# Kernel tuning notes

Measured on AMD Instinct MI355X. Metric: run time of the kernel, lower is better.

The kernel has to match this reference:

```python
"""One bidirectional hybrid encoder layer with post-norm DeepNorm residuals.

Sub-layer 1 (token mixing, Griffin-style parallel gated branches on the same input x):
  a single combined input projection produces
    [dilated sliding-window attention q|k|v (12 heads in 3 dilation groups) |
     differential attention q|k|v (4 heads) | per-channel gate logits (2 x D_MODEL)];
  each branch output (512 wide) is projected to D_MODEL, the two are merged by
  per-channel sigmoid gates, then one output projection.
Sub-layer 2: expert-choice routed SwiGLU experts (each sequence is its own routing set).
Residuals: x <- LayerNorm(ALPHA * x + sublayer(x)).

Inputs: x (BATCH, SEQ, D_MODEL) float32; per-layer weights with a leading DEPTH axis.
Output: (BATCH, SEQ, D_MODEL).
"""
import math
import jax
import jax.numpy as jnp
from jax import lax

D_MODEL = 2048
BATCH = 4
SEQ = 4096
DEPTH = 1

HEAD_DIM = 128
DIL_GROUPS = ((128, 1), (512, 4), (2048, 16))
DIL_HEADS_PER_GROUP = 4
N_DIL_HEADS = len(DIL_GROUPS) * DIL_HEADS_PER_GROUP
N_DIFF_HEADS = 4
DIFF_DIM = HEAD_DIM // 2
BRANCH_WIDTH = DIL_HEADS_PER_GROUP * HEAD_DIM
N_BRANCHES = 2
ROPE_THETA = 500000.0
ROPE_FRACTION = 4
N_EXPERTS = 16
EXPERT_FF = 2048
EC_CAPACITY = 2
LN_EPS = 1e-5
DIFF_NORM_EPS = 1e-5
Q_BLOCK = 128
ALPHA = (2 * DEPTH) ** 0.25
BETA = (8 * DEPTH) ** -0.25
NEG_INF = -1e30

A_QKV = N_DIL_HEADS * HEAD_DIM
B_QK = N_DIFF_HEADS * 2 * DIFF_DIM
B_V = N_DIFF_HEADS * HEAD_DIM
GATE_COLS = N_BRANCHES * D_MODEL


def _normal(key, shape, scale):
    return jax.random.normal(key, shape, jnp.float32) * scale


def layer_norm(x, g, b):
    x32 = x.astype(jnp.float32)
    mu = jnp.mean(x32, axis=-1, keepdims=True)
    var = jnp.mean(jnp.square(x32 - mu), axis=-1, keepdims=True)
    y = (x32 - mu) * lax.rsqrt(var + LN_EPS) * g.astype(jnp.float32) + b.astype(jnp.float32)
    return y.astype(x.dtype)


def rope_partial(x, pos):
    """Rotary (half-split form) on the first dh/ROPE_FRACTION dims of the last axis.
    x: (B, S, ..., dh); pos: (S,) int."""
    dh = x.shape[-1]
    rot = dh // ROPE_FRACTION
    half = rot // 2
    inv_freq = ROPE_THETA ** (-2.0 * jnp.arange(half, dtype=jnp.float32) / rot)
    ang = pos.astype(jnp.float32)[:, None] * inv_freq[None, :]
    shape = (1, pos.shape[0]) + (1,) * (x.ndim - 3) + (half,)
    cos = jnp.cos(ang).reshape(shape).astype(x.dtype)
    sin = jnp.sin(ang).reshape(shape).astype(x.dtype)
    x1 = x[..., :half]
    x2 = x[..., half:rot]
    return jnp.concatenate([x1 * cos - x2 * sin, x2 * cos + x1 * sin, x[..., rot:]], axis=-1)


def band_attention(q, k, v, half):
    """Banded bidirectional attention: query i sees keys j with |i - j| <= half.
    q, k, v: (B, N, L, dh). Returns out (B, N, L, dh) and log-sum-exp (B, N, L) float32."""
    b_, n_, L, dh = q.shape
    qb = half
    nb = -(-L // qb)
    Lp = nb * qb
    qp = jnp.pad(q, ((0, 0), (0, 0), (0, Lp - L), (0, 0)))
    kv_pad = ((0, 0), (0, 0), (half, Lp - L + half), (0, 0))
    kp = jnp.pad(k, kv_pad)
    vp = jnp.pad(v, kv_pad)
    kb = qb + 2 * half
    idx = (jnp.arange(nb) * qb)[:, None] + jnp.arange(kb)[None, :]
    k_blk = kp[:, :, idx]
    v_blk = vp[:, :, idx]
    q_blk = qp.reshape(b_, n_, nb, qb, dh)
    s = jnp.einsum('bniqd,bnikd->bniqk', q_blk, k_blk).astype(jnp.float32) * (dh ** -0.5)
    qpos = (jnp.arange(nb) * qb)[:, None] + jnp.arange(qb)[None, :]
    kpos = (idx - half)[:, None, :]
    valid = (jnp.abs(qpos[:, :, None] - kpos) <= half) & (kpos >= 0) & (kpos < L)
    s = jnp.where(valid, s, NEG_INF)
    m = jnp.max(s, axis=-1, keepdims=True)
    p = jnp.exp(s - m)
    den = jnp.sum(p, axis=-1, keepdims=True)
    o = jnp.einsum('bniqk,bnikd->bniqd', (p / den).astype(v.dtype), v_blk)
    lse = (m + jnp.log(den))[..., 0]
    o = o.reshape(b_, n_, Lp, dh)[:, :, :L]
    lse = lse.reshape(b_, n_, Lp)[:, :, :L]
    return o, lse


def dilated_attention(q, k, v):
    """LongNet-style mixture of dilations, bidirectional.
    q, k, v: (B, S, G, H, dh) with rotary already applied; group g uses DIL_GROUPS[g].
    Keys are gathered by stride (phase-interleaved subsequences), attended in a band of
    window/(2*dilation) strided steps on each side, and head h of every group is
    combined across groups weighted by its softmax denominator. Returns (B, S, H, dh)."""
    b_, S, _, H, dh = q.shape
    outs, lses = [], []
    for g, (window, r) in enumerate(DIL_GROUPS):
        L = S // r

        def to_strided(t):
            return t.reshape(b_, L, r, H, dh).transpose(0, 3, 2, 1, 4).reshape(b_, H * r, L, dh)

        o, lse = band_attention(to_strided(q[:, :, g]), to_strided(k[:, :, g]),
                                to_strided(v[:, :, g]), window // (2 * r))
        outs.append(o.reshape(b_, H, r, L, dh).transpose(0, 3, 2, 1, 4).reshape(b_, S, H, dh))
        lses.append(lse.reshape(b_, H, r, L).transpose(0, 3, 2, 1).reshape(b_, S, H))
    o = jnp.stack(outs, axis=2)
    w = jax.nn.softmax(jnp.stack(lses, axis=2), axis=2)
    return jnp.sum(o * w[..., None].astype(o.dtype), axis=2)


def diff_attention(q, k, v, lam, norm_w, lambda_init):
    """Bidirectional differential attention, swept over Q_BLOCK-query blocks.
    q, k: (B, S, H, 2, dc) rotary applied; v: (B, S, H, dv). Returns (B, S, H, dv)."""
    b_, S, H, _, dc = q.shape
    dv = v.shape[-1]
    nb = S // Q_BLOCK
    kt = k.transpose(0, 2, 3, 1, 4)
    vt = v.transpose(0, 2, 1, 3)
    q_blocks = q.transpose(0, 2, 3, 1, 4).reshape(b_, H, 2, nb, Q_BLOCK, dc).transpose(3, 0, 1, 2, 4, 5)
    scale = dc ** -0.5

    def one_block(qb):
        s = jnp.einsum('bhcqd,bhckd->bhcqk', qb, kt).astype(jnp.float32) * scale
        p = jax.nn.softmax(s, axis=-1)
        a = p[:, :, 0] - lam * p[:, :, 1]
        return jnp.einsum('bhqk,bhkd->bhqd', a.astype(vt.dtype), vt)

    o = lax.map(one_block, q_blocks)
    o = o.transpose(1, 0, 3, 2, 4).reshape(b_, S, H, dv)
    o32 = o.astype(jnp.float32)
    o32 = o32 * lax.rsqrt(jnp.mean(jnp.square(o32), axis=-1, keepdims=True) + DIFF_NORM_EPS)
    o32 = o32 * norm_w.astype(jnp.float32) * (1.0 - lambda_init)
    return o32.astype(v.dtype)


def expert_choice_ffn(x, w_router, w_gate, w_up, w_down):
    """Expert-choice routing; each sequence is its own routing set.
    x: (B, S, D). Each expert picks its top-C tokens of the sequence by affinity."""
    b_, S, D = x.shape
    cap = EC_CAPACITY * S // N_EXPERTS
    aff = jax.nn.softmax(jnp.einsum('bsd,de->bse', x, w_router).astype(jnp.float32), axis=-1)
    gates, idx = lax.top_k(aff.transpose(0, 2, 1), cap)
    xin = jax.vmap(lambda xb, ib: xb[ib])(x, idx)
    h = jax.nn.silu(jnp.einsum('becd,edf->becf', xin, w_gate)) * jnp.einsum('becd,edf->becf', xin, w_up)
    out = jnp.einsum('becf,efd->becd', h, w_down) * gates[..., None].astype(x.dtype)
    y = jax.vmap(lambda ib, ob: jnp.zeros((S, D), x.dtype).at[ib.reshape(-1)].add(ob.reshape(-1, D)))(idx, out)
    return y


def setup_inputs(seed: int = 0) -> dict:
    key = jax.random.key(seed)
    ks = jax.random.split(key, 20)
    d_sc = D_MODEL ** -0.5
    x = _normal(ks[0], (BATCH, SEQ, D_MODEL), 1.0)
    w_in = jnp.concatenate([
        _normal(ks[1], (DEPTH, D_MODEL, 2 * A_QKV), d_sc),
        _normal(ks[2], (DEPTH, D_MODEL, A_QKV), d_sc * BETA),
        _normal(ks[3], (DEPTH, D_MODEL, 2 * B_QK), d_sc),
        _normal(ks[4], (DEPTH, D_MODEL, B_V), d_sc * BETA),
        _normal(ks[5], (DEPTH, D_MODEL, GATE_COLS), d_sc),
    ], axis=-1)
    lambda_q1 = _normal(ks[6], (DEPTH, DIFF_DIM), 0.1)
    lambda_k1 = _normal(ks[7], (DEPTH, DIFF_DIM), 0.1)
    lambda_q2 = _normal(ks[8], (DEPTH, DIFF_DIM), 0.1)
    lambda_k2 = _normal(ks[9], (DEPTH, DIFF_DIM), 0.1)
    diff_norm_w = 1.0 + _normal(ks[10], (DEPTH, HEAD_DIM), 0.01)
    w_branch = _normal(ks[11], (DEPTH, N_BRANCHES, BRANCH_WIDTH, D_MODEL), BRANCH_WIDTH ** -0.5 * BETA)
    w_out = _normal(ks[12], (DEPTH, D_MODEL, D_MODEL), d_sc * BETA)
    ln1_g = 1.0 + _normal(ks[13], (DEPTH, D_MODEL), 0.01)
    ln1_b = _normal(ks[14], (DEPTH, D_MODEL), 0.01)
    w_router = _normal(ks[15], (DEPTH, D_MODEL, N_EXPERTS), d_sc)
    w_gate = _normal(ks[16], (DEPTH, N_EXPERTS, D_MODEL, EXPERT_FF), d_sc * BETA)
    w_up = _normal(ks[17], (DEPTH, N_EXPERTS, D_MODEL, EXPERT_FF), d_sc * BETA)
    w_down = _normal(ks[18], (DEPTH, N_EXPERTS, EXPERT_FF, D_MODEL), EXPERT_FF ** -0.5 * BETA)
    k_ln2g, k_ln2b = jax.random.split(ks[19])
    ln2_g = 1.0 + _normal(k_ln2g, (DEPTH, D_MODEL), 0.01)
    ln2_b = _normal(k_ln2b, (DEPTH, D_MODEL), 0.01)
    return {"x": x, "w_in": w_in, "lambda_q1": lambda_q1, "lambda_k1": lambda_k1,
            "lambda_q2": lambda_q2, "lambda_k2": lambda_k2, "diff_norm_w": diff_norm_w,
            "w_branch": w_branch, "w_out": w_out, "ln1_g": ln1_g, "ln1_b": ln1_b,
            "w_router": w_router, "w_gate": w_gate, "w_up": w_up, "w_down": w_down,
            "ln2_g": ln2_g, "ln2_b": ln2_b}


def reference(x, w_in, lambda_q1, lambda_k1, lambda_q2, lambda_k2, diff_norm_w,
              w_branch, w_out, ln1_g, ln1_b, w_router, w_gate, w_up, w_down, ln2_g, ln2_b):
    b_, S, D = x.shape
    pos = jnp.arange(S)
    o1 = A_QKV
    o2 = 2 * A_QKV
    o3 = 3 * A_QKV
    o4 = o3 + B_QK
    o5 = o4 + B_QK
    o6 = o5 + B_V
    n_groups = len(DIL_GROUPS)
    for l in range(DEPTH):
        lambda_init = 0.8 - 0.6 * math.exp(-0.3 * l)
        z = jnp.einsum('bsd,dc->bsc', x, w_in[l])
        qa = z[..., :o1].reshape(b_, S, n_groups, DIL_HEADS_PER_GROUP, HEAD_DIM)
        ka = z[..., o1:o2].reshape(b_, S, n_groups, DIL_HEADS_PER_GROUP, HEAD_DIM)
        va = z[..., o2:o3].reshape(b_, S, n_groups, DIL_HEADS_PER_GROUP, HEAD_DIM)
        qb = z[..., o3:o4].reshape(b_, S, N_DIFF_HEADS, 2, DIFF_DIM)
        kb = z[..., o4:o5].reshape(b_, S, N_DIFF_HEADS, 2, DIFF_DIM)
        vb = z[..., o5:o6].reshape(b_, S, N_DIFF_HEADS, HEAD_DIM)
        gate = jax.nn.sigmoid(z[..., o6:].reshape(b_, S, N_BRANCHES, D))
        out_a = dilated_attention(rope_partial(qa, pos), rope_partial(ka, pos), va)
        lam = (jnp.exp(jnp.sum(lambda_q1[l].astype(jnp.float32) * lambda_k1[l].astype(jnp.float32)))
               - jnp.exp(jnp.sum(lambda_q2[l].astype(jnp.float32) * lambda_k2[l].astype(jnp.float32)))
               + lambda_init)
        out_b = diff_attention(rope_partial(qb, pos), rope_partial(kb, pos), vb, lam, diff_norm_w[l], lambda_init)
        branches = jnp.stack([out_a.reshape(b_, S, BRANCH_WIDTH), out_b.reshape(b_, S, BRANCH_WIDTH)], axis=2)
        branch_d = jnp.einsum('bsgc,gcd->bsgd', branches, w_branch[l])
        merged = jnp.sum(gate * branch_d, axis=2)
        mix = jnp.einsum('bsd,de->bse', merged, w_out[l])
        x = layer_norm(ALPHA * x + mix, ln1_g[l], ln1_b[l])
        y = expert_choice_ffn(x, w_router[l], w_gate[l], w_up[l], w_down[l])
        x = layer_norm(ALPHA * x + y, ln2_g[l], ln2_b[l])
    return x
```

## Files before the change

kernel.hip:

```cpp
#include <hip/hip_runtime.h>
#include <hip/hip_cooperative_groups.h>
#include <cstdio>
#include <cstdint>
namespace cg = cooperative_groups;

#define LAS __attribute__((address_space(3)))
typedef unsigned short bf16_t;
typedef short bf16x8 __attribute__((ext_vector_type(8)));
typedef short s16x4 __attribute__((ext_vector_type(4)));
typedef float f32x4 __attribute__((ext_vector_type(4)));
typedef float f32x16 __attribute__((ext_vector_type(16)));
typedef unsigned u32x4 __attribute__((ext_vector_type(4)));
typedef unsigned u32x2 __attribute__((ext_vector_type(2)));
typedef int i32x4 __attribute__((ext_vector_type(4)));
typedef int i32x8 __attribute__((ext_vector_type(8)));

constexpr int T_TOK = 16384, DM = 2048, SEQ = 4096, NB = 4, ZC = 10240, NE = 16, CAP = 512;
constexpr float ALPHA = 1.189207115002721f;
constexpr float LN_EPS = 1e-5f;
constexpr float SX8 = 8.f, SW8 = 64.f, SH8 = 16.f, SWG8 = 32.f;
constexpr int LDS_BG = 67584, LDS_BARW = 135168;
constexpr int LDS_BYTES = LDS_BARW + 64;
constexpr int NTHREADS = 512;
#ifndef PHASE_MASK
#define PHASE_MASK 0xFFFF
#endif
#ifndef REP_MASK
#define REP_MASK 0
#endif
#define REPS(k) for (int rep_ = 0; rep_ < 1 + ((REP_MASK >> (k)) & 1); ++rep_)

constexpr size_t MiB = (size_t)1 << 20;
constexpr size_t WS_WGUT = 0, WS_WDT = 128 * MiB;
constexpr size_t WS_XB = 384 * MiB, WS_WINT = 448 * MiB, WS_Z = 488 * MiB;
constexpr size_t WS_XG = 384 * MiB, WS_YS = 384 * MiB, WS_H = 512 * MiB;
constexpr size_t WS_WBT = 808 * MiB, WS_WOT = 812 * MiB, WS_COSA = 820 * MiB, WS_SINA = WS_COSA + 256 * 1024,
                 WS_COSB = WS_SINA + 256 * 1024, WS_SINB = WS_COSB + 128 * 1024, WS_WRT = 821 * MiB,
                 WS_AFFT = 822 * MiB, WS_SLOT = 823 * MiB, WS_GATE = 824 * MiB, WS_LSEG = 825 * MiB;
constexpr size_t WS_BR = 826 * MiB, WS_MERGED = 858 * MiB, WS_OG = 922 * MiB, WS_O0 = 970 * MiB;
constexpr size_t WS_X1B = 922 * MiB;
constexpr size_t WS_GF = 192 * MiB;
constexpr size_t WS_MIX = 576 * MiB;
constexpr size_t WS_X8 = 320 * MiB, WS_WING8 = 352 * MiB;
constexpr size_t WS_BARW = 1002 * MiB, WS_END = 1002 * MiB + 16384;

struct Params { const float* in[17]; float* out; unsigned char* ws; };

typedef __bf16 bf16x2_t __attribute__((ext_vector_type(2)));
typedef float f32x2_t __attribute__((ext_vector_type(2)));
__device__ __forceinline__ unsigned cvt_pk_bf16(float lo, float hi) { const f32x2_t v = {lo, hi}; const bf16x2_t b = __builtin_convertvector(v, bf16x2_t); return __builtin_bit_cast(unsigned, b); }
__device__ __forceinline__ unsigned cvt_pk4_fp8(float a, float b, float c, float d) { int w = __builtin_amdgcn_cvt_pk_fp8_f32(a, b, 0, false); w = __builtin_amdgcn_cvt_pk_fp8_f32(c, d, w, true); return (unsigned)w; }
__device__ __forceinline__ float bf_lo(unsigned w) { return __uint_as_float(w << 16); }
__device__ __forceinline__ float bf_hi(unsigned w) { return __uint_as_float(w & 0xffff0000u); }
__device__ __forceinline__ bf16_t f2bf(float f) { unsigned u = __float_as_uint(f); u += 0x7FFFu + ((u >> 16) & 1u); return (bf16_t)(u >> 16); }
template <int K> __device__ __forceinline__ float swz_xor(float v) { return __int_as_float(__builtin_amdgcn_ds_swizzle(__float_as_int(v), (K << 10) | 0x1f)); }
__device__ __forceinline__ float half_sum(float v) { v += swz_xor<1>(v); v += swz_xor<2>(v); v += swz_xor<4>(v); v += swz_xor<8>(v); v += swz_xor<16>(v); return v; }
__device__ __forceinline__ float wave_sum(float v) {
    v = half_sum(v);
    auto rr = __builtin_amdgcn_permlane32_swap(__float_as_uint(v), __float_as_uint(v), false, false);
    return __uint_as_float(rr[0]) + __uint_as_float(rr[1]);
}
__device__ __forceinline__ int fresh_tid() { int t = __builtin_amdgcn_workitem_id_x(); asm volatile("" : "+v"(t)); return t; }
#define LDS_WAIT() asm volatile("s_waitcnt lgkmcnt(0)" ::: "memory")


#define XB_TMO      128
#define XB_XCNT(j)  (256  + 64 * (j))
#define XB_XSUB(j)  (1280 + 64 * (j))
#define XB_XGEN(j)  (2304 + 64 * (j))
#define XB_TOP      3328
#define XB_TOPGEN   3392
#define XCD_BAR_WORDS 3456
#define XB_SPIN_CAP (1u << 18)
__device__ __forceinline__ unsigned xb_ld(unsigned* p)              { return __hip_atomic_load(p, __ATOMIC_RELAXED, __HIP_MEMORY_SCOPE_AGENT); }
__device__ __forceinline__ unsigned xb_add(unsigned* p, unsigned v) { return __hip_atomic_fetch_add(p, v, __ATOMIC_RELAXED, __HIP_MEMORY_SCOPE_AGENT); }
__device__ __forceinline__ unsigned xb_xcc_id() { return (unsigned)__builtin_amdgcn_s_getreg((3 << 11) | 20) & 0xFu; }
#define XB_SPIN(cond, bar) do { unsigned _sp = 0; while (cond) { __builtin_amdgcn_s_sleep(1); \
    if ((++_sp & 255u) == 0u) { if (xb_ld(&(bar)[XB_TMO])) break; if (_sp > XB_SPIN_CAP) { atomicAdd(&(bar)[XB_TMO], 1u); break; } } } } while (0)
struct XcdBarrier { unsigned* bar; unsigned x; volatile LAS unsigned* st; };
__device__ __forceinline__ XcdBarrier xcd_barrier_post(unsigned* bar, volatile LAS unsigned* st) {
    XcdBarrier b; b.bar = bar; b.x = xb_xcc_id(); b.st = st;
    if (fresh_tid() == 0) (void)xb_add(&bar[XB_XCNT(b.x)], 1u);
    return b;
}
__device__ __forceinline__ void xcd_barrier_complete(unsigned* bar, unsigned x, unsigned& nloc, unsigned& nx) {
    const unsigned G = gridDim.x * gridDim.y * gridDim.z;
    unsigned sum, cnt, mine, sp = 0u;
    for (;;) {
        sum = 0u; cnt = 0u; mine = 0u;
#pragma unroll
        for (unsigned j = 0; j < 16; ++j) { const unsigned c = xb_ld(&bar[XB_XCNT(j)]); sum += c; cnt += (c > 0u) ? 1u : 0u; mine = (j == x) ? c : mine; }
        if (sum == G) break;
        __builtin_amdgcn_s_sleep(1);
        if ((++sp & 255u) == 0u) { if (xb_ld(&bar[XB_TMO])) break; if (sp > XB_SPIN_CAP) { atomicAdd(&bar[XB_TMO], 1u); break; } }
    }
    nloc = mine > 0u ? mine : 1u; nx = cnt > 0u ? cnt : 1u;
}
__device__ __forceinline__ void xcd_barrier(const XcdBarrier& b) {
    asm volatile("s_waitcnt vmcnt(0)" ::: "memory");
    __syncthreads();
    if (fresh_tid() == 0) {
        unsigned* bar = b.bar;
        __builtin_amdgcn_s_waitcnt(0);
        unsigned nloc = b.st[0], nx = b.st[1];
// ... 303 lines not shown
            }
    }
};
struct EpiOut {
    static constexpr int MID_T = 0; static constexpr bool PERM = true;
    bf16_t* MIX;
    __device__ __forceinline__ void operator()(const f32x4 (&acc)[2][2][4][2], const Unit& u, int wr, int wc, int fr, int fq) const {
        asm volatile("" : "+v"(fr), "+v"(fq));
        const int row0 = u.pm * BM + wr * 64 + fr, col0 = u.pn * BM + wc * 32 + 8 * fq;
#pragma unroll
        for (int ai = 0; ai < 2; ++ai)
#pragma unroll
            for (int m = 0; m < 4; ++m) {
                bf16_t* rowp = MIX + (size_t)(row0 + ai * HALF + m * 16) * DM + col0;
#pragma unroll
                for (int bj = 0; bj < 2; ++bj) { const f32x4 y0 = acc[ai][bj][m][0], y1 = acc[ai][bj][m][1];
                    u32x4 w; w.x = cvt_pk_bf16(y0[0], y0[1]); w.y = cvt_pk_bf16(y0[2], y0[3]); w.z = cvt_pk_bf16(y1[0], y1[1]); w.w = cvt_pk_bf16(y1[2], y1[3]);
                    *(u32x4*)(rowp + bj * HALF) = w; }
            }
    }
};
struct EpiUp {
    static constexpr int MID_T = 0; static constexpr bool PERM = true;
    unsigned char* H8;
    __device__ __forceinline__ void operator()(const f32x4 (&acc)[2][2][4][2], const Unit& u, int wr, int wc, int fr, int fq) const {
        asm volatile("" : "+v"(fr), "+v"(fq));
        const int pn0 = u.pn & 15;
        const int row0 = u.pm * BM + wr * 64 + fr, col0 = pn0 * HALF + wc * 32 + 8 * fq;
        constexpr float SC = 1.f / (SX8 * SW8);
#pragma unroll
        for (int ai = 0; ai < 2; ++ai)
#pragma unroll
            for (int m = 0; m < 4; ++m) {
                unsigned char* rowp = H8 + (size_t)(row0 + ai * HALF + m * 16) * DM + col0;
                u32x2 w8;
#pragma unroll
                for (int n = 0; n < 2; ++n) {
                    const f32x4 gt = acc[ai][0][m][n] * SC, up = acc[ai][1][m][n] * (SC * SH8); f32x4 h;
#pragma unroll
                    for (int j = 0; j < 4; ++j) h[j] = gt[j] * __builtin_amdgcn_rcpf(1.f + __expf(-gt[j])) * up[j];
                    w8[n] = cvt_pk4_fp8(h[0], h[1], h[2], h[3]);
                }
                *(u32x2*)rowp = w8;
            }
    }
};
struct EpiDown {
    static constexpr int MID_T = 0; static constexpr bool PERM = true;
    bf16_t* YS; const float* gate;
    __device__ __forceinline__ void operator()(const f32x4 (&acc)[2][2][4][2], const Unit& u, int wr, int wc, int fr, int fq) const {
        asm volatile("" : "+v"(fr), "+v"(fq));
        const int pn0 = u.pn & 7;
        const int row0 = u.pm * BM + wr * 64 + fr, col0 = pn0 * BM + wc * 32 + 8 * fq;
#pragma unroll
        for (int ai = 0; ai < 2; ++ai)
#pragma unroll
            for (int m = 0; m < 4; ++m) {
                const int row = row0 + ai * HALF + m * 16; const float gt = gate[row] * (1.f / (SH8 * SW8));
                bf16_t* rowp = YS + (size_t)row * DM + col0;
#pragma unroll
                for (int bj = 0; bj < 2; ++bj) { const f32x4 y0 = acc[ai][bj][m][0] * gt, y1 = acc[ai][bj][m][1] * gt;
                    u32x4 w; w.x = cvt_pk_bf16(y0[0], y0[1]); w.y = cvt_pk_bf16(y0[2], y0[3]); w.z = cvt_pk_bf16(y1[0], y1[1]); w.w = cvt_pk_bf16(y1[2], y1[3]);
                    *(u32x4*)(rowp + bj * HALF) = w; }
            }
    }
};
}


struct BgConv { const float* w0; const float* w1; const float* w2; unsigned char* WGUT; unsigned char* WDT; int NGW; int pad; };
struct BgState { int it, pend, par, tick; };
constexpr int BG_ITEMS = 3 * 65536;
__device__ __forceinline__ void bg_decode(const BgConv bg, int it, const float*& src, unsigned char*& dst) {
    const int mat = it >> 16, r = it & 65535, e = r >> 12, r2 = r & 4095, kb = r2 >> 6, nb = r2 & 63, k0 = 32 * kb, n0 = 32 * nb;
    src = (mat == 0 ? bg.w0 : mat == 1 ? bg.w1 : bg.w2) + ((size_t)e * DM + k0) * DM + n0;
    if (mat == 2) dst = bg.WDT + ((size_t)e * DM + n0) * DM + k0;
    else dst = bg.WGUT + ((size_t)e * 4096 + (n0 >> 7) * 256 + mat * 128 + (n0 & 127)) * DM + k0;
}
template <bool WAIT = true> __device__ __forceinline__ void bg_finish(const BgConv bg, int& pend, int par, LAS unsigned char* scr, int lane) {
    if (pend < 0) return;
    const float* src; unsigned char* dst; bg_decode(bg, pend, src, dst);
    if (WAIT) asm volatile("s_waitcnt vmcnt(0)" ::: "memory");
    const int c = lane & 1, n = lane >> 1;
    const LAS float* s0 = (const LAS float*)(scr + par * 4224 + (2 * c) * 1056) + n;
    const LAS float* s1 = (const LAS float*)(scr + par * 4224 + (2 * c + 1) * 1056) + n;
    u32x4 o;
    o.x = cvt_pk4_fp8(s0[0 * 32] * SW8, s0[1 * 32] * SW8, s0[2 * 32] * SW8, s0[3 * 32] * SW8); o.y = cvt_pk4_fp8(s0[4 * 32] * SW8, s0[5 * 32] * SW8, s0[6 * 32] * SW8, s0[7 * 32] * SW8);
    o.z = cvt_pk4_fp8(s1[0 * 32] * SW8, s1[1 * 32] * SW8, s1[2 * 32] * SW8, s1[3 * 32] * SW8); o.w = cvt_pk4_fp8(s1[4 * 32] * SW8, s1[5 * 32] * SW8, s1[6 * 32] * SW8, s1[7 * 32] * SW8);
    *(u32x4*)(dst + (size_t)n * DM + 16 * c) = o;
    LDS_WAIT();
    pend = -1;
}
__device__ __forceinline__ void bg_issue(const BgConv bg, int& it, int& pend, int& par, LAS unsigned char* scr, int lane) {
    if (it >= BG_ITEMS) return;
    const float* src; unsigned char* dst; bg_decode(bg, it, src, dst);
    par ^= 1;
    const float* lp = src + (size_t)(lane >> 3) * DM + (lane & 7) * 4;
#pragma unroll
    for (int i = 0; i < 4; ++i) __builtin_amdgcn_global_load_lds((const unsigned*)(lp + (size_t)(8 * i) * DM), (LAS unsigned*)(scr + par * 4224 + i * 1056), 16, 0, 0);
    pend = it; it += bg.NGW;
}

namespace att {
#define KSWZ128(row, colB) ((row) * 256 + ((colB) ^ (((row) & 7) << 4)))
#define KSWZ64(row, colB) ((row) * 128 + ((colB) ^ (((row) & 7) << 4)))
#define SBAR() __builtin_amdgcn_sched_barrier(0)
__device__ __forceinline__ int crow(int r, int hi) { return (r & 3) + 8 * (r >> 2) + 4 * hi; }
__device__ __forceinline__ int v_st(int k, int c) { const int kk = (k & ~0xC) | ((k & 4) << 1) | ((k & 8) >> 1); return ((kk >> 3) * 4 + (c >> 5)) * 512 + ((kk & 7) * 32 + (c & 31)) * 2; }
__device__ __forceinline__ int v_rd_base(int lane) { return ((lane & 3) << 3) | (((lane >> 2) & 3) << 6) | (((lane >> 4) & 1) << 5) | (((lane >> 5) & 1) << 8); }
constexpr int v_rd_off(int d0, int ks, int half) { return d0 * 512 + ks * 4096 + half * 2048; }
template <int OFF> __device__ __forceinline__ s16x4 tr_read(int vb) { s16x4 r; asm volatile("ds_read_b64_tr_b16 %0, %1 offset:%2" : "=&v"(r) : "v"(vb), "i"(OFF) : "memory"); return r; }
template <int D0> __device__ __forceinline__ void pv_one(f32x16& od, int vb, bf16x8 pa0, bf16x8 pa1, bf16x8 pa2, bf16x8 pa3) {
    const s16x4 l0 = tr_read<v_rd_off(D0, 0, 0)>(vb), h0 = tr_read<v_rd_off(D0, 0, 1)>(vb), l1 = tr_read<v_rd_off(D0, 1, 0)>(vb), h1 = tr_read<v_rd_off(D0, 1, 1)>(vb);
    const s16x4 l2 = tr_read<v_rd_off(D0, 2, 0)>(vb), h2 = tr_read<v_rd_off(D0, 2, 1)>(vb), l3 = tr_read<v_rd_off(D0, 3, 0)>(vb), h3 = tr_read<v_rd_off(D0, 3, 1)>(vb);
    asm volatile("s_waitcnt lgkmcnt(0)" ::: "memory"); SBAR();
#define PK(L, H) (bf16x8){L[0], L[1], L[2], L[3], H[0], H[1], H[2], H[3]}
    od = __builtin_amdgcn_mfma_f32_32x32x16_bf16(pa0, PK(l0, h0), od, 0, 0, 0);
    od = __builtin_amdgcn_mfma_f32_32x32x16_bf16(pa1, PK(l1, h1), od, 0, 0, 0);
    od = __builtin_amdgcn_mfma_f32_32x32x16_bf16(pa2, PK(l2, h2), od, 0, 0, 0);
    od = __builtin_amdgcn_mfma_f32_32x32x16_bf16(pa3, PK(l3, h3), od, 0, 0, 0);
#undef PK
}

template <int DQK, bool BAND>
__device__ __forceinline__ void attn_pass(const bf16_t* __restrict__ Qw, const bf16_t* __restrict__ Kb, const bf16_t* __restrict__ Vb, size_t kvs,
                                          int ntiles, int key0, int L, int qpos, int t_lo, int t_hi, LAS char* lds, f32x16 (&o)[4], float& m_reg, float& l_reg, const BgConv bg, BgState& bs) {
    constexpr float SCALE = DQK == 128 ? 0.08838834764831845f : 0.125f;
    constexpr float C = SCALE * 1.4426950408889634f;
    constexpr float THR = 8.f;
    constexpr int ND0 = DQK / 16;
    const int tid = fresh_tid(), wid = __builtin_amdgcn_readfirstlane(tid >> 6), lane = tid & 63, r32 = lane & 31, hi = lane >> 5;
    LAS char* V_lds = lds; LAS char* K_lds = lds + 32768;
    LAS float* al_l = (LAS float*)(lds + 65536) + wid * 64;
    LAS unsigned char* bgscr = (LAS unsigned char*)lds + LDS_BG + wid * 8448;
    bf16x8 qr[ND0];
#pragma unroll
    for (int d0 = 0; d0 < ND0; ++d0) qr[d0] = *(const bf16x8*)(Qw + d0 * 16);
    const int sr = tid >> 4, sc = (tid & 15) * 8, vst0 = v_st(sr, sc), vst1 = v_st(32 + sr, sc);
    const int kr64 = tid >> 3, kc64 = (tid & 7) * 8;
    const int vb0 = (int)(unsigned)(size_t)V_lds + v_rd_base(lane);
    bf16x8 vs0, vs1, ks0, ks1;
#define KPOS(j, row) ({ int _p = key0 + 64 * (j) + (row); if (BAND) { _p = _p < 0 ? 0 : (_p >= L ? L - 1 : _p); } (size_t)_p; })
#define SLOAD(j) do { const size_t _p0 = KPOS(j, sr) * kvs, _p1 = KPOS(j, 32 + sr) * kvs; \
        vs0 = *(const bf16x8*)(Vb + _p0 + sc); vs1 = *(const bf16x8*)(Vb + _p1 + sc); \
        if (DQK == 128) { ks0 = *(const bf16x8*)(Kb + _p0 + sc); ks1 = *(const bf16x8*)(Kb + _p1 + sc); } \
        else { ks0 = *(const bf16x8*)(Kb + KPOS(j, kr64) * kvs + kc64); } } while (0)
#define SWRITE(b) do { *(LAS bf16x8*)(V_lds + (b) * 16384 + vst0) = vs0; *(LAS bf16x8*)(V_lds + (b) * 16384 + vst1) = vs1; \
        if (DQK == 128) { *(LAS bf16x8*)(K_lds + (b) * 16384 + KSWZ128(sr, sc * 2)) = ks0; *(LAS bf16x8*)(K_lds + (b) * 16384 + KSWZ128(32 + sr, sc * 2)) = ks1; } \
        else { *(LAS bf16x8*)(K_lds + (b) * 16384 + KSWZ64(kr64, kc64 * 2)) = ks0; } } while (0)
    __syncthreads();
    SLOAD(0); SWRITE(0);
    for (int j = 0; j < ntiles; ++j) {
        __syncthreads();
        constexpr bool SHADOW = (DQK == 64);
        if (SHADOW) { if (bs.pend >= 0) asm volatile("s_waitcnt vmcnt(0)" ::: "memory"); }
        else bg_finish<true>(bg, bs.pend, bs.par, bgscr, lane);
        if (j + 1 < ntiles) SLOAD(j + 1);
#define BG_STEP() do { bg_finish<false>(bg, bs.pend, bs.par, bgscr, lane); if (bs.tick != 2) bg_issue(bg, bs.it, bs.pend, bs.par, bgscr, lane); bs.tick = bs.tick == 2 ? 0 : bs.tick + 1; } while (0)
        if (!SHADOW || (BAND && !(j >= t_lo && j <= t_hi))) BG_STEP();
        if (!BAND || (j >= t_lo && j <= t_hi)) {
            const LAS char* Kt = K_lds + (j & 1) * 16384;
            f32x16 p0 = {}, p1 = {};
#pragma unroll
            for (int d0 = 0; d0 < ND0; ++d0) { const int cb = (d0 * 16 + hi * 8) * 2;
                const bf16x8 b0 = *(const LAS bf16x8*)(Kt + (DQK == 128 ? KSWZ128(r32, cb) : KSWZ64(r32, cb)));
                const bf16x8 b1 = *(const LAS bf16x8*)(Kt + (DQK == 128 ? KSWZ128(32 + r32, cb) : KSWZ64(32 + r32, cb)));
                p0 = __builtin_amdgcn_mfma_f32_32x32x16_bf16(b0, qr[d0], p0, 0, 0, 0);
                p1 = __builtin_amdgcn_mfma_f32_32x32x16_bf16(b1, qr[d0], p1, 0, 0, 0); }
            if (SHADOW) { SBAR(); BG_STEP(); SBAR(); }
            unsigned vmask = 0xffffffffu;
            if (BAND) { vmask = 0u; const int kb = key0 + 64 * j;
#pragma unroll
                for (int r = 0; r < 16; ++r) { const int k0p = kb + crow(r, hi), k1p = k0p + 32; const int d0p = qpos - k0p, d1p = qpos - k1p;
                    const bool v0 = (d0p <= 64) && (d0p >= -64) && (k0p >= 0) && (k0p < L), v1 = (d1p <= 64) && (d1p >= -64) && (k1p >= 0) && (k1p < L);
                    vmask |= (v0 ? 1u : 0u) << r; vmask |= (v1 ? 1u : 0u) << (16 + r);
                    p0[r] = v0 ? p0[r] : -1e30f; p1[r] = v1 ? p1[r] : -1e30f; } }
            float pmax = p0[0];
#pragma unroll
            for (int r = 1; r < 16; ++r) pmax = fmaxf(pmax, p0[r]);
#pragma unroll
            for (int r = 0; r < 16; ++r) pmax = fmaxf(pmax, p1[r]);
            { auto rr = __builtin_amdgcn_permlane32_swap(__float_as_uint(pmax), __float_as_uint(pmax), false, false); pmax = fmaxf(__uint_as_float(rr[0]), __uint_as_float(rr[1])); }
            float mn, alpha;
            if (__all(pmax - m_reg <= THR / SCALE)) { mn = m_reg; alpha = 1.f; }
            else { mn = fmaxf(m_reg, pmax); alpha = __builtin_amdgcn_exp2f((m_reg - mn) * C); m_reg = mn; }
            const float mnC = -mn * C;
#pragma unroll
            for (int r = 0; r < 16; ++r) { p0[r] = __builtin_amdgcn_exp2f(fmaf(p0[r], C, mnC)); p1[r] = __builtin_amdgcn_exp2f(fmaf(p1[r], C, mnC)); }
            if (BAND) {
#pragma unroll
                for (int r = 0; r < 16; ++r) { p0[r] = ((vmask >> r) & 1u) ? p0[r] : 0.f; p1[r] = ((vmask >> (16 + r)) & 1u) ? p1[r] : 0.f; } }
            float ps = 0.f;
#pragma unroll
            for (int r = 0; r < 16; ++r) ps += p0[r];
#pragma unroll
            for (int r = 0; r < 16; ++r) ps += p1[r];
            { auto rr = __builtin_amdgcn_permlane32_swap(__float_as_uint(ps), __float_as_uint(ps), false, false); ps = __uint_as_float(rr[0]) + __uint_as_float(rr[1]); }
            l_reg = l_reg * alpha + ps;
            bf16x8 pa0, pa1, pa2, pa3;
#define PK4(P, BASE, OUT) do { unsigned a0 = cvt_pk_bf16(P[BASE + 0], P[BASE + 1]), a1 = cvt_pk_bf16(P[BASE + 2], P[BASE + 3]); \
        unsigned b0 = cvt_pk_bf16(P[BASE + 4], P[BASE + 5]), b1 = cvt_pk_bf16(P[BASE + 6], P[BASE + 7]); \
        auto r0 = __builtin_amdgcn_permlane32_swap(a0, b0, false, false); auto r1 = __builtin_amdgcn_permlane32_swap(a1, b1, false, false); \
        u32x4 w = {r0[0], r1[0], r0[1], r1[1]}; OUT = *reinterpret_cast<bf16x8*>(&w); } while (0)
            PK4(p0, 0, pa0); PK4(p0, 8, pa1); PK4(p1, 0, pa2); PK4(p1, 8, pa3);
#undef PK4
            if (__any(alpha < 1.f)) {
                if (hi == 0) al_l[r32] = alpha;
                LDS_WAIT();
#pragma unroll
                for (int r = 0; r < 16; ++r) { const float a = al_l[crow(r, hi)];
#pragma unroll
                    for (int d = 0; d < 4; ++d) o[d][r] *= a; }
            }
            const int vb = vb0 + (j & 1) * 16384;
            pv_one<0>(o[0], vb, pa0, pa1, pa2, pa3); pv_one<1>(o[1], vb, pa0, pa1, pa2, pa3); pv_one<2>(o[2], vb, pa0, pa1, pa2, pa3); pv_one<3>(o[3], vb, pa0, pa1, pa2, pa3);
        }
        if (j + 1 < ntiles) SWRITE((j + 1) & 1);
    }
#undef BG_STEP
#undef KPOS
#undef SLOAD
#undef SWRITE
}
}

__device__ __forceinline__ void transpose_item(const float* __restrict__ src, int N, bf16_t* __restrict__ dst, int dK, LAS float* scr, int lane) {
#pragma unroll 8
    for (int i = 0; i < 32; ++i) { const int kk = 2 * i + (lane >> 5); scr[kk * 33 + (lane & 31)] = src[(size_t)kk * N + (lane & 31)]; }
    LDS_WAIT();
    const int c = lane & 7;
#pragma unroll
    for (int j = 0; j < 4; ++j) { const int n = (lane >> 3) + 8 * j; const LAS float* s = scr + (8 * c) * 33 + n;
        u32x4 o; o.x = cvt_pk_bf16(s[0 * 33], s[1 * 33]); o.y = cvt_pk_bf16(s[2 * 33], s[3 * 33]); o.z = cvt_pk_bf16(s[4 * 33], s[5 * 33]); o.w = cvt_pk_bf16(s[6 * 33], s[7 * 33]);
        *(u32x4*)(dst + (size_t)n * dK + 8 * c) = o; }
    LDS_WAIT();
}

__device__ __forceinline__ void transpose_item_fp8(const float* __restrict__ src, int N, unsigned char* __restrict__ dst, int dK, float sc, LAS float* scr, int lane) {
#pragma unroll 8
    for (int i = 0; i < 32; ++i) { const int kk = 2 * i + (lane >> 5); scr[kk * 33 + (lane & 31)] = src[(size_t)kk * N + (lane & 31)]; }
    LDS_WAIT();
    const int c = lane & 7;
#pragma unroll
    for (int j = 0; j < 4; ++j) { const int n = (lane >> 3) + 8 * j; const LAS float* s = scr + (8 * c) * 33 + n;
        u32x2 o; o.x = cvt_pk4_fp8(s[0 * 33] * sc, s[1 * 33] * sc, s[2 * 33] * sc, s[3 * 33] * sc); o.y = cvt_pk4_fp8(s[4 * 33] * sc, s[5 * 33] * sc, s[6 * 33] * sc, s[7 * 33] * sc);
        *(u32x2*)(dst + (size_t)n * dK + 8 * c) = o; }
    LDS_WAIT();
}

__device__ __forceinline__ void phase0(const Params& p, LAS unsigned char* lds, int vcu, int G) {
    unsigned char* ws = p.ws;
    const int tid = fresh_tid(), wave = tid >> 6, lane = tid & 63;
    const int gw = vcu * 8 + wave, NGW = G * 8;
    LAS float* scr = (LAS float*)(lds + wave * 8448);
    { const float* x = p.in[0]; bf16_t* xb = (bf16_t*)(ws + WS_XB); const size_t n8 = (size_t)T_TOK * DM / 8;
      for (size_t i = (size_t)blockIdx.x * NTHREADS + tid; i < n8; i += (size_t)G * NTHREADS) {
          const f32x4 a = *(const f32x4*)(x + i * 8), b = *(const f32x4*)(x + i * 8 + 4);
          u32x4 o; o.x = cvt_pk_bf16(a[0], a[1]); o.y = cvt_pk_bf16(a[2], a[3]); o.z = cvt_pk_bf16(b[0], b[1]); o.w = cvt_pk_bf16(b[2], b[3]);
          *(u32x4*)(xb + i * 8) = o;
          u32x2 o8; o8.x = cvt_pk4_fp8(a[0] * SX8, a[1] * SX8, a[2] * SX8, a[3] * SX8); o8.y = cvt_pk4_fp8(b[0] * SX8, b[1] * SX8, b[2] * SX8, b[3] * SX8);
          *(u32x2*)(ws + WS_X8 + i * 8) = o8; } }
    { const float* w_in = p.in[1]; const float* w_br = p.in[7]; const float* w_out = p.in[8];
      bf16_t* WINT = (bf16_t*)(ws + WS_WINT); bf16_t* WBT = (bf16_t*)(ws + WS_WBT); bf16_t* WOT = (bf16_t*)(ws + WS_WOT);
      for (int it = gw; it < 10240 + 1024 + 2048; it += NGW) {
          int r = it;
          if (r < 10240) { const int kb = r / 320, nb = r % 320;
              if (nb >= 144 && nb < 192) transpose_item(w_in + (size_t)(64 * kb) * ZC + 32 * nb, ZC, WINT + (size_t)(32 * nb) * DM + 64 * kb, DM, scr, lane);
              else transpose_item_fp8(w_in + (size_t)(64 * kb) * ZC + 32 * nb, ZC, ws + WS_WING8 + (size_t)(32 * (nb < 144 ? nb : nb - 48)) * DM + 64 * kb, DM, SWG8, scr, lane);
              continue; }
          r -= 10240;
          if (r < 1024) { const int g = r >> 9, r2 = r & 511, kb = r2 >> 6, nb = r2 & 63; transpose_item(w_br + ((size_t)g * 512 + 64 * kb) * DM + 32 * nb, DM, WBT + (size_t)(32 * nb) * 1024 + g * 512 + 64 * kb, 1024, scr, lane); continue; }
          r -= 1024;
          { const int kb = r >> 6, nb = r & 63; transpose_item(w_out + (size_t)(64 * kb) * DM + 32 * nb, DM, WOT + (size_t)(32 * nb) * DM + 64 * kb, DM, scr, lane); }
      } }
    { float* cosA = (float*)(ws + WS_COSA); float* sinA = (float*)(ws + WS_SINA); float* cosB = (float*)(ws + WS_COSB); float* sinB = (float*)(ws + WS_SINB);
      const int gt = blockIdx.x * NTHREADS + tid, NGT = G * NTHREADS;
      for (int i = gt; i < SEQ * 16; i += NGT) { const int pos = i >> 4, k = i & 15; const float inv = (float)pow(500000.0, -(double)k / 16.0); const float ang = (float)pos * inv; cosA[i] = cosf(ang); sinA[i] = sinf(ang); }
      for (int i = gt; i < SEQ * 8; i += NGT) { const int pos = i >> 3, k = i & 7; const float inv = (float)pow(500000.0, -(double)k / 8.0); const float ang = (float)pos * inv; cosB[i] = cosf(ang); sinB[i] = sinf(ang); }
      const float* wr = p.in[11]; float* wrt = (float*)(ws + WS_WRT);
      for (int i = gt; i < NE * DM; i += NGT) { const int e = i >> 11, d = i & (DM - 1); wrt[i] = wr[d * NE + e]; } }
}

__device__ __forceinline__ void moe_weight_convert(LAS unsigned char* lds, const BgConv bg, BgState& bs) {
    const int tid = fresh_tid(), wave = __builtin_amdgcn_readfirstlane(tid >> 6), lane = tid & 63;
    LAS unsigned char* scr = lds + LDS_BG + wave * 8448;
    for (;;) { bg_finish(bg, bs.pend, bs.par, scr, lane); if (bs.it >= BG_ITEMS) break; bg_issue(bg, bs.it, bs.pend, bs.par, scr, lane); }
}
__device__ __forceinline__ void bg_drain(LAS unsigned char* lds, const BgConv bg, BgState& bs) {
    const int tid = fresh_tid(), wave = __builtin_amdgcn_readfirstlane(tid >> 6), lane = tid & 63;
    bg_finish(bg, bs.pend, bs.par, lds + LDS_BG + wave * 8448, lane);
}

__device__ __forceinline__ void dil_item(const Params& p, LAS unsigned char* lds, int idx, const BgConv bg, BgState& bs) {
    using namespace att;
    unsigned char* ws = p.ws;
    const bf16_t* Z = (const bf16_t*)(ws + WS_Z); bf16_t* OG = (bf16_t*)(ws + WS_OG); float* LSEG = (float*)(ws + WS_LSEG);
    const int tid = fresh_tid(), wid = __builtin_amdgcn_readfirstlane(tid >> 6), lane = tid & 63, r32 = lane & 31, hi = lane >> 5;
    const int sub = idx & 15, h = (idx >> 4) & 3, bgi = idx >> 6, g = bgi % 3, b = bgi / 3;
    const int lr = g * 2, r = 1 << lr, L = SEQ >> lr, phase = sub & (r - 1), qb = sub >> lr;
    const int head = g * 4 + h;
    const int qpos = qb * 256 + wid * 32 + r32;
    const size_t tokq = (size_t)b * SEQ + phase + (size_t)r * qpos;
    const bf16_t* Qw = Z + tokq * ZC + head * 128 + hi * 8;
    const bf16_t* Kb = Z + ((size_t)b * SEQ + phase) * ZC + 1536 + head * 128;
    const bf16_t* Vb = Z + ((size_t)b * SEQ + phase) * ZC + 3072 + head * 128;
    f32x16 o[4] = {}; float m_reg = -1e30f, l_reg = 0.f;
    attn_pass<128, true>(Qw, Kb, Vb, (size_t)r * ZC, 6, qb * 256 - 64, L, qpos, wid >> 1, (wid >> 1) + 2, (LAS char*)lds, o, m_reg, l_reg, bg, bs);
    LAS float* li_l = (LAS float*)(lds + 65536) + wid * 64 + 32;
    int r32e = r32, hie = hi; asm volatile("" : "+v"(r32e), "+v"(hie));
    if (hie == 0) { li_l[r32e] = l_reg; const size_t tq = (size_t)b * SEQ + phase + (size_t)r * (qb * 256 + wid * 32 + r32e); LSEG[((size_t)g * T_TOK + tq) * 4 + h] = m_reg * 0.08838834764831845f + __logf(l_reg); }
    LDS_WAIT();
#pragma unroll
    for (int rr = 0; rr < 16; ++rr) { const int row = crow(rr, hie); const float rl = 1.f / li_l[row];
        const size_t tok = (size_t)b * SEQ + phase + (size_t)r * (qb * 256 + wid * 32 + row);
        bf16_t* op = OG + ((size_t)g * T_TOK + tok) * 512 + h * 128 + r32e;
#pragma unroll
        for (int d0 = 0; d0 < 4; ++d0) op[d0 * 32] = f2bf(o[d0][rr] * rl);
        asm volatile("" ::: "memory"); }
    LDS_WAIT();
}

__device__ __forceinline__ void diff_item(const Params& p, LAS unsigned char* lds, int item, const BgConv bg, BgState& bs) {
    using namespace att;
    unsigned char* ws = p.ws;
    const bf16_t* Z = (const bf16_t*)(ws + WS_Z); float* O0 = (float*)(ws + WS_O0); bf16_t* BR = (bf16_t*)(ws + WS_BR);
    const int tid = fresh_tid(), wid = __builtin_amdgcn_readfirstlane(tid >> 6), lane = tid & 63, r32 = lane & 31, hi = lane >> 5;
    const int b = item >> 6, h = (item >> 4) & 3, qb = item & 15;
    const size_t tok0 = (size_t)b * SEQ + qb * 256 + wid * 32;
    LAS float* li_l = (LAS float*)(lds + 65536) + wid * 64 + 32;
    for (int c = 0; c < 2; ++c) {
        const bf16_t* Qw = Z + (tok0 + r32) * ZC + 4608 + h * 128 + c * 64 + hi * 8;
        const bf16_t* Kb = Z + ((size_t)b * SEQ) * ZC + 5120 + h * 128 + c * 64;
        const bf16_t* Vb = Z + ((size_t)b * SEQ) * ZC + 5632 + h * 128;
        f32x16 o[4] = {}; float m_reg = -1e30f, l_reg = 0.f;
        attn_pass<64, false>(Qw, Kb, Vb, (size_t)ZC, SEQ / 64, 0, SEQ, 0, 0, SEQ / 64 - 1, (LAS char*)lds, o, m_reg, l_reg, bg, bs);
        int r32e = r32, hie = hi, lanee = lane; asm volatile("" : "+v"(r32e), "+v"(hie), "+v"(lanee));
        if (hie == 0) li_l[r32e] = l_reg;
        LDS_WAIT();
        if (c == 0) {
#pragma unroll
            for (int rr = 0; rr < 16; ++rr) { const int row = crow(rr, hie); const float rl = 1.f / li_l[row];
                float* op = O0 + (tok0 + row) * 512 + h * 128 + r32e;
#pragma unroll
                for (int d0 = 0; d0 < 4; ++d0) op[d0 * 32] = o[d0][rr] * rl;
                asm volatile("" ::: "memory"); }
        } else {
            const float s1 = wave_sum(p.in[2][lanee] * p.in[3][lanee]), s2 = wave_sum(p.in[4][lanee] * p.in[5][lanee]);
            const float lam = __expf(s1) - __expf(s2) + 0.2f;
            const float* nw = p.in[6];
            float nwv[4];
#pragma unroll
            for (int d0 = 0; d0 < 4; ++d0) nwv[d0] = nw[d0 * 32 + r32e] * 0.8f;
#pragma unroll
            for (int rr = 0; rr < 16; ++rr) { const int row = crow(rr, hie); const float rl = 1.f / li_l[row];
                const float* ip = O0 + (tok0 + row) * 512 + h * 128 + r32e;
                float v[4], ss = 0.f;
#pragma unroll
                for (int d0 = 0; d0 < 4; ++d0) { v[d0] = ip[d0 * 32] - lam * (o[d0][rr] * rl); ss += v[d0] * v[d0]; }
                ss = half_sum(ss);
                const float rinv = rsqrtf(ss * (1.f / 128.f) + 1e-5f);
                bf16_t* op = BR + (tok0 + row) * 1024 + 512 + h * 128 + r32e;
#pragma unroll
                for (int d0 = 0; d0 < 4; ++d0) op[d0 * 32] = f2bf(v[d0] * rinv * nwv[d0]);
                asm volatile("" ::: "memory"); }
        }
        LDS_WAIT();
    }
}

__device__ __forceinline__ void combine_rows(const Params& p, int vcu, int G) {
    unsigned char* ws = p.ws;
    const bf16_t* OG = (const bf16_t*)(ws + WS_OG); const float* LSEG = (const float*)(ws + WS_LSEG); bf16_t* BR = (bf16_t*)(ws + WS_BR);
    const int tid = fresh_tid(), wave = tid >> 6, lane = tid & 63;
    const int h = lane >> 4;
    for (int t = vcu * 8 + wave; t < T_TOK; t += G * 8) {
        const float l0 = LSEG[((size_t)0 * T_TOK + t) * 4 + h], l1 = LSEG[((size_t)1 * T_TOK + t) * 4 + h], l2 = LSEG[((size_t)2 * T_TOK + t) * 4 + h];
        const float mx = fmaxf(l0, fmaxf(l1, l2)); float w0 = __expf(l0 - mx), w1 = __expf(l1 - mx), w2 = __expf(l2 - mx); const float inv = 1.f / (w0 + w1 + w2); w0 *= inv; w1 *= inv; w2 *= inv;
        const u32x4 a = *(const u32x4*)(OG + ((size_t)0 * T_TOK + t) * 512 + lane * 8), bq = *(const u32x4*)(OG + ((size_t)1 * T_TOK + t) * 512 + lane * 8), cq = *(const u32x4*)(OG + ((size_t)2 * T_TOK + t) * 512 + lane * 8);
        u32x4 o;
#pragma unroll
        for (int k = 0; k < 4; ++k) { const float lo = w0 * bf_lo(a[k]) + w1 * bf_lo(bq[k]) + w2 * bf_lo(cq[k]), hi2 = w0 * bf_hi(a[k]) + w1 * bf_hi(bq[k]) + w2 * bf_hi(cq[k]); o[k] = cvt_pk_bf16(lo, hi2); }
        *(u32x4*)(BR + (size_t)t * 1024 + lane * 8) = o;
    }
}

__device__ __forceinline__ void ln1_router(const Params& p, LAS unsigned char* lds, int vcu, int G) {
    unsigned char* ws = p.ws;
    const float* V1 = p.in[0]; const bf16_t* MIX = (const bf16_t*)(ws + WS_MIX); unsigned char* X1B = ws + WS_X1B;     const float* wrt = (const float*)(ws + WS_WRT); float* AFFT = (float*)(ws + WS_AFFT);
    const float* g1 = p.in[9]; const float* b1 = p.in[10];
    const int tid = fresh_tid(), wave = tid >> 6, lane = tid & 63;
    __syncthreads();
// ... 228 lines not shown
```

Before: 1.710 ms.

## Triple-buffer dilated attention K/V tiles via direct global-to-LDS DMA

```diff
diff --git a/kernel.hip b/kernel.hip
--- a/kernel.hip
+++ b/kernel.hip
@@ -19,7 +19,7 @@
 constexpr float ALPHA = 1.189207115002721f;
 constexpr float LN_EPS = 1e-5f;
 constexpr float SX8 = 8.f, SW8 = 64.f, SH8 = 16.f, SWG8 = 32.f;
-constexpr int LDS_BG = 67584, LDS_BARW = 135168;
+constexpr int LDS_BG = 100352, LDS_BGW = 4224, LDS_BARW = 135168;
 constexpr int LDS_BYTES = LDS_BARW + 64;
 constexpr int NTHREADS = 512;
 #ifndef PHASE_MASK
@@ -489,8 +489,8 @@
     const float* src; unsigned char* dst; bg_decode(bg, pend, src, dst);
     if (WAIT) asm volatile("s_waitcnt vmcnt(0)" ::: "memory");
     const int c = lane & 1, n = lane >> 1;
-    const LAS float* s0 = (const LAS float*)(scr + par * 4224 + (2 * c) * 1056) + n;
-    const LAS float* s1 = (const LAS float*)(scr + par * 4224 + (2 * c + 1) * 1056) + n;
+    const LAS float* s0 = (const LAS float*)(scr + (2 * c) * 1056) + n;
+    const LAS float* s1 = (const LAS float*)(scr + (2 * c + 1) * 1056) + n;
     u32x4 o;
     o.x = cvt_pk4_fp8(s0[0 * 32] * SW8, s0[1 * 32] * SW8, s0[2 * 32] * SW8, s0[3 * 32] * SW8); o.y = cvt_pk4_fp8(s0[4 * 32] * SW8, s0[5 * 32] * SW8, s0[6 * 32] * SW8, s0[7 * 32] * SW8);
     o.z = cvt_pk4_fp8(s1[0 * 32] * SW8, s1[1 * 32] * SW8, s1[2 * 32] * SW8, s1[3 * 32] * SW8); o.w = cvt_pk4_fp8(s1[4 * 32] * SW8, s1[5 * 32] * SW8, s1[6 * 32] * SW8, s1[7 * 32] * SW8);
@@ -504,7 +504,7 @@
     par ^= 1;
     const float* lp = src + (size_t)(lane >> 3) * DM + (lane & 7) * 4;
 #pragma unroll
-    for (int i = 0; i < 4; ++i) __builtin_amdgcn_global_load_lds((const unsigned*)(lp + (size_t)(8 * i) * DM), (LAS unsigned*)(scr + par * 4224 + i * 1056), 16, 0, 0);
+    for (int i = 0; i < 4; ++i) __builtin_amdgcn_global_load_lds((const unsigned*)(lp + (size_t)(8 * i) * DM), (LAS unsigned*)(scr + i * 1056), 16, 0, 0);
     pend = it; it += bg.NGW;
 }
 
@@ -539,7 +539,7 @@
     const int tid = fresh_tid(), wid = __builtin_amdgcn_readfirstlane(tid >> 6), lane = tid & 63, r32 = lane & 31, hi = lane >> 5;
     LAS char* V_lds = lds; LAS char* K_lds = lds + 32768;
     LAS float* al_l = (LAS float*)(lds + 65536) + wid * 64;
-    LAS unsigned char* bgscr = (LAS unsigned char*)lds + LDS_BG + wid * 8448;
+    LAS unsigned char* bgscr = (LAS unsigned char*)lds + LDS_BG + wid * LDS_BGW;
     bf16x8 qr[ND0];
 #pragma unroll
     for (int d0 = 0; d0 < ND0; ++d0) qr[d0] = *(const bf16x8*)(Qw + d0 * 16);
@@ -628,6 +628,100 @@
 #undef KPOS
 #undef SLOAD
 #undef SWRITE
+}
+
+__device__ __forceinline__ void attn_pass_band_dma(const bf16_t* __restrict__ Qw, const bf16_t* __restrict__ Kb, const bf16_t* __restrict__ Vb, size_t kvs,
+                                                   int key0, int L, int qpos, int t_lo, int t_hi, LAS char* lds, f32x16 (&o)[4], float& m_reg, float& l_reg, const BgConv bg, BgState& bs) {
+    constexpr int DQK = 128, ND0 = 8, ntiles = 6; constexpr bool BAND = true;
+    constexpr float SCALE = 0.08838834764831845f, C = SCALE * 1.4426950408889634f, THR = 8.f;
+    const int tid = fresh_tid(), wid = __builtin_amdgcn_readfirstlane(tid >> 6), lane = tid & 63, r32 = lane & 31, hi = lane >> 5;
+    LAS char* V_lds = lds; LAS char* K_lds = lds + 49152;
+    LAS float* al_l = (LAS float*)(lds + 98304) + wid * 64;
+    bf16x8 qr[ND0];
+#pragma unroll
+    for (int d0 = 0; d0 < ND0; ++d0) qr[d0] = *(const bf16x8*)(Qw + d0 * 16);
+    const int vb0 = (int)(unsigned)(size_t)V_lds + v_rd_base(lane);
+    int vrow[2], vcol[2], krow[2], kcol[2];
+#pragma unroll
+    for (int i = 0; i < 2; ++i) { const int g = (i * 8 + wid) * 64 + lane;
+        const int sub = g >> 5, within = g & 31, kk = (sub >> 2) * 8 + (within >> 2);
+        vrow[i] = (kk & ~0xC) | ((kk & 4) << 1) | ((kk & 8) >> 1); vcol[i] = (sub & 3) * 32 + (within & 3) * 8;
+        krow[i] = g >> 4; kcol[i] = (((g & 15) ^ (krow[i] & 7))) * 8; }
+#define KPOSC(j, row) ({ int _p = key0 + 64 * (j) + (row); _p = _p < 0 ? 0 : (_p >= L ? L - 1 : _p); (size_t)_p; })
+#define DMA_TILE(j, b) do { _Pragma("unroll") for (int _i = 0; _i < 2; ++_i) { \
+        __builtin_amdgcn_global_load_lds((const unsigned*)(Vb + KPOSC(j, vrow[_i]) * kvs + vcol[_i]), (LAS unsigned*)(V_lds + (b) * 16384 + (_i * 8 + wid) * 1024), 16, 0, 0); \
+        __builtin_amdgcn_global_load_lds((const unsigned*)(Kb + KPOSC(j, krow[_i]) * kvs + kcol[_i]), (LAS unsigned*)(K_lds + (b) * 16384 + (_i * 8 + wid) * 1024), 16, 0, 0); } } while (0)
+    asm volatile("s_waitcnt vmcnt(0) lgkmcnt(0)" ::: "memory"); __builtin_amdgcn_s_barrier(); asm volatile("" ::: "memory");
+    DMA_TILE(0, 0); DMA_TILE(1, 1);
+    int cur = 0;
+    for (int j = 0; j < ntiles; ++j) {
+        if (j + 1 < ntiles) asm volatile("s_waitcnt vmcnt(4)" ::: "memory"); else asm volatile("s_waitcnt vmcnt(0)" ::: "memory");
+        asm volatile("s_waitcnt lgkmcnt(0)" ::: "memory"); __builtin_amdgcn_s_barrier(); asm volatile("" ::: "memory");
+        { LAS unsigned char* bgscr = (LAS unsigned char*)lds + LDS_BG + wid * LDS_BGW;
+          bg_finish<false>(bg, bs.pend, bs.par, bgscr, lane);
+          if (j + 1 < ntiles) bg_issue(bg, bs.it, bs.pend, bs.par, bgscr, lane); }
+        if (j + 2 < ntiles) { const int nb = cur == 0 ? 2 : cur - 1; DMA_TILE(j + 2, nb); }
+        if (j >= t_lo && j <= t_hi) {
+            const LAS char* Kt = K_lds + cur * 16384;
+            f32x16 p0 = {}, p1 = {};
+#pragma unroll
+            for (int d0 = 0; d0 < ND0; ++d0) { const int cb = (d0 * 16 + hi * 8) * 2;
+                const bf16x8 b0 = *(const LAS bf16x8*)(Kt + (DQK == 128 ? KSWZ128(r32, cb) : KSWZ64(r32, cb)));
+                const bf16x8 b1 = *(const LAS bf16x8*)(Kt + (DQK == 128 ? KSWZ128(32 + r32, cb) : KSWZ64(32 + r32, cb)));
+                p0 = __builtin_amdgcn_mfma_f32_32x32x16_bf16(b0, qr[d0], p0, 0, 0, 0);
+                p1 = __builtin_amdgcn_mfma_f32_32x32x16_bf16(b1, qr[d0], p1, 0, 0, 0); }
+            unsigned vmask = 0xffffffffu;
+            if (BAND) { vmask = 0u; const int kb = key0 + 64 * j;
+#pragma unroll
+                for (int r = 0; r < 16; ++r) { const int k0p = kb + crow(r, hi), k1p = k0p + 32; const int d0p = qpos - k0p, d1p = qpos - k1p;
+                    const bool v0 = (d0p <= 64) && (d0p >= -64) && (k0p >= 0) && (k0p < L), v1 = (d1p <= 64) && (d1p >= -64) && (k1p >= 0) && (k1p < L);
+                    vmask |= (v0 ? 1u : 0u) << r; vmask |= (v1 ? 1u : 0u) << (16 + r);
+                    p0[r] = v0 ? p0[r] : -1e30f; p1[r] = v1 ? p1[r] : -1e30f; } }
+            float pmax = p0[0];
+#pragma unroll
+            for (int r = 1; r < 16; ++r) pmax = fmaxf(pmax, p0[r]);
+#pragma unroll
+            for (int r = 0; r < 16; ++r) pmax = fmaxf(pmax, p1[r]);
+            { auto rr = __builtin_amdgcn_permlane32_swap(__float_as_uint(pmax), __float_as_uint(pmax), false, false); pmax = fmaxf(__uint_as_float(rr[0]), __uint_as_float(rr[1])); }
+            float mn, alpha;
+            if (__all(pmax - m_reg <= THR / SCALE)) { mn = m_reg; alpha = 1.f; }
+            else { mn = fmaxf(m_reg, pmax); alpha = __builtin_amdgcn_exp2f((m_reg - mn) * C); m_reg = mn; }
+            const float mnC = -mn * C;
+#pragma unroll
+            for (int r = 0; r < 16; ++r) { p0[r] = __builtin_amdgcn_exp2f(fmaf(p0[r], C, mnC)); p1[r] = __builtin_amdgcn_exp2f(fmaf(p1[r], C, mnC)); }
+            if (BAND) {
+#pragma unroll
+                for (int r = 0; r < 16; ++r) { p0[r] = ((vmask >> r) & 1u) ? p0[r] : 0.f; p1[r] = ((vmask >> (16 + r)) & 1u) ? p1[r] : 0.f; } }
+            float ps = 0.f;
+#pragma unroll
+            for (int r = 0; r < 16; ++r) ps += p0[r];
+#pragma unroll
+            for (int r = 0; r < 16; ++r) ps += p1[r];
+            { auto rr = __builtin_amdgcn_permlane32_swap(__float_as_uint(ps), __float_as_uint(ps), false, false); ps = __uint_as_float(rr[0]) + __uint_as_float(rr[1]); }
+            l_reg = l_reg * alpha + ps;
+            bf16x8 pa0, pa1, pa2, pa3;
+#define PK4(P, BASE, OUT) do { unsigned a0 = cvt_pk_bf16(P[BASE + 0], P[BASE + 1]), a1 = cvt_pk_bf16(P[BASE + 2], P[BASE + 3]); \
+        unsigned b0 = cvt_pk_bf16(P[BASE + 4], P[BASE + 5]), b1 = cvt_pk_bf16(P[BASE + 6], P[BASE + 7]); \
+        auto r0 = __builtin_amdgcn_permlane32_swap(a0, b0, false, false); auto r1 = __builtin_amdgcn_permlane32_swap(a1, b1, false, false); \
+        u32x4 w = {r0[0], r1[0], r0[1], r1[1]}; OUT = *reinterpret_cast<bf16x8*>(&w); } while (0)
+            PK4(p0, 0, pa0); PK4(p0, 8, pa1); PK4(p1, 0, pa2); PK4(p1, 8, pa3);
+#undef PK4
+            if (__any(alpha < 1.f)) {
+                if (hi == 0) al_l[r32] = alpha;
+                LDS_WAIT();
+#pragma unroll
+                for (int r = 0; r < 16; ++r) { const float a = al_l[crow(r, hi)];
+#pragma unroll
+                    for (int d = 0; d < 4; ++d) o[d][r] *= a; }
+            }
+            const int vb = vb0 + cur * 16384;
+            pv_one<0>(o[0], vb, pa0, pa1, pa2, pa3); pv_one<1>(o[1], vb, pa0, pa1, pa2, pa3); pv_one<2>(o[2], vb, pa0, pa1, pa2, pa3); pv_one<3>(o[3], vb, pa0, pa1, pa2, pa3);
+        }
+        cur = cur == 2 ? 0 : cur + 1;
+    }
+    asm volatile("s_waitcnt vmcnt(0) lgkmcnt(0)" ::: "memory");
+#undef KPOSC
+#undef DMA_TILE
 }
 }
 
@@ -690,12 +784,12 @@
 
 __device__ __forceinline__ void moe_weight_convert(LAS unsigned char* lds, const BgConv bg, BgState& bs) {
     const int tid = fresh_tid(), wave = __builtin_amdgcn_readfirstlane(tid >> 6), lane = tid & 63;
-    LAS unsigned char* scr = lds + LDS_BG + wave * 8448;
+    LAS unsigned char* scr = lds + LDS_BG + wave * LDS_BGW;
     for (;;) { bg_finish(bg, bs.pend, bs.par, scr, lane); if (bs.it >= BG_ITEMS) break; bg_issue(bg, bs.it, bs.pend, bs.par, scr, lane); }
 }
 __device__ __forceinline__ void bg_drain(LAS unsigned char* lds, const BgConv bg, BgState& bs) {
     const int tid = fresh_tid(), wave = __builtin_amdgcn_readfirstlane(tid >> 6), lane = tid & 63;
-    bg_finish(bg, bs.pend, bs.par, lds + LDS_BG + wave * 8448, lane);
+    bg_finish(bg, bs.pend, bs.par, lds + LDS_BG + wave * LDS_BGW, lane);
 }
 
 __device__ __forceinline__ void dil_item(const Params& p, LAS unsigned char* lds, int idx, const BgConv bg, BgState& bs) {
@@ -712,8 +806,8 @@
     const bf16_t* Kb = Z + ((size_t)b * SEQ + phase) * ZC + 1536 + head * 128;
     const bf16_t* Vb = Z + ((size_t)b * SEQ + phase) * ZC + 3072 + head * 128;
     f32x16 o[4] = {}; float m_reg = -1e30f, l_reg = 0.f;
-    attn_pass<128, true>(Qw, Kb, Vb, (size_t)r * ZC, 6, qb * 256 - 64, L, qpos, wid >> 1, (wid >> 1) + 2, (LAS char*)lds, o, m_reg, l_reg, bg, bs);
-    LAS float* li_l = (LAS float*)(lds + 65536) + wid * 64 + 32;
+    attn_pass_band_dma(Qw, Kb, Vb, (size_t)r * ZC, qb * 256 - 64, L, qpos, wid >> 1, (wid >> 1) + 2, (LAS char*)lds, o, m_reg, l_reg, bg, bs);
+    LAS float* li_l = (LAS float*)(lds + 98304) + wid * 64 + 32;
     int r32e = r32, hie = hi; asm volatile("" : "+v"(r32e), "+v"(hie));
     if (hie == 0) { li_l[r32e] = l_reg; const size_t tq = (size_t)b * SEQ + phase + (size_t)r * (qb * 256 + wid * 32 + r32e); LSEG[((size_t)g * T_TOK + tq) * 4 + h] = m_reg * 0.08838834764831845f + __logf(l_reg); }
     LDS_WAIT();
```

New measurement: 1.705 ms. No clear change (-0.3%).
